# Optimization experiments

Hardware: AMD Instinct MI355X
Metric: run time of the kernel (lower is better)

The kernel has to match this reference:

```python
import jax, jax.numpy as jnp
from jax import lax

D_MODEL = 1024
BATCH = 8
SEQ = 2048
DEPTH = 1
DEC_BATCH = 128
DEC_SEQ = 4
PAST_LEN = 16384

N_META = 16
D_MIX = D_MODEL
D_TM = D_MIX // 2
TM_HEAD = 64
TM_HEADS = D_TM // TM_HEAD
DECAY_RANK = 64
AAA_RANK = 64
GATE_RANK = 128
D_TM_PROJ = 3 * D_TM + DECAY_RANK + AAA_RANK + GATE_RANK
D_LRU = D_MIX - D_TM
LRU_BLOCKS = 8
LRU_BLOCK = D_LRU // LRU_BLOCKS
LRU_CONV_W = 4
LRU_C = 8.0
D_IN_PROJ = D_TM_PROJ + 2 * D_LRU
D_FF = 3 * D_MODEL
FFN_CONV_W = 3
EPS = 1e-6
GN_EPS = 64e-5


def _rms(x, g):
    xf = x.astype(jnp.float32)
    y = xf * lax.rsqrt(jnp.mean(xf * xf, -1, keepdims=True) + EPS)
    return (y * g.astype(jnp.float32)).astype(x.dtype)


def _causal_dwconv(x, buf, w, b):
    width = w.shape[0]
    seq = x.shape[1]
    xc = jnp.concatenate([buf.astype(x.dtype), x], axis=1)
    y = b + xc[:, 0:seq] * w[0]
    for j in range(1, width):
        y = y + xc[:, j:j + seq] * w[j]
    return y.astype(x.dtype), xc[:, seq:]


def _rwkv7(u, shift_buf, s0, mu, w0, w_up, a0, a_up, g_up, k_k, k_a, r_k, gn_g, gn_b):
    f32 = jnp.float32
    bsz, seq = u.shape[0], u.shape[1]
    prev = jnp.concatenate([shift_buf[:, None].astype(u.dtype), u[:, :-1]], axis=1)
    um = (u + (prev - u) * mu).astype(f32)
    cuts = [D_TM, 2 * D_TM, 3 * D_TM, 3 * D_TM + DECAY_RANK, 3 * D_TM + DECAY_RANK + AAA_RANK]
    r, k, v, xw, xa, xg = jnp.split(um, cuts, axis=-1)
    w_log = -jax.nn.softplus(-(w0 + jnp.tanh(xw) @ w_up)) - 0.5
    decay = jnp.exp(-jnp.exp(w_log))
    a = jax.nn.sigmoid(a0 + xa @ a_up)
    g = jax.nn.sigmoid(xg) @ g_up
    kk = k * k_k
    k = k * (1.0 + (a - 1.0) * k_a)
    heads = lambda t: t.astype(f32).reshape(bsz, seq, TM_HEADS, TM_HEAD)
    rh, kh, vh, dh, ah, kkh = map(heads, (r, k, v, decay, a, kk))
    kkh = kkh * lax.rsqrt(jnp.maximum(jnp.sum(kkh * kkh, -1, keepdims=True), 1e-24))

    def step(s, inp):
        r_t, d_t, k_t, v_t, kk_t, a_t = inp
        s_kk = jnp.einsum('bhvk,bhk->bhv', s, kk_t)
        s = (s * d_t[:, :, None, :]
             - s_kk[..., None] * (kk_t * a_t)[:, :, None, :]
             + v_t[..., None] * k_t[:, :, None, :])
        return s, jnp.einsum('bhvk,bhk->bhv', s, r_t)

    xs = tuple(jnp.moveaxis(t, 1, 0) for t in (rh, dh, kh, vh, kkh, ah))
    s_new, ys = lax.scan(step, s0.astype(f32), xs)
    y = jnp.moveaxis(ys, 0, 1)
    mean = jnp.mean(y, -1, keepdims=True)
    var = jnp.mean(jnp.square(y - mean), -1, keepdims=True)
    y = ((y - mean) * lax.rsqrt(var + GN_EPS)).reshape(bsz, seq, D_TM) * gn_g + gn_b
    bonus = (jnp.sum(rh * kh * r_k, -1, keepdims=True) * vh).reshape(bsz, seq, D_TM)
    out = (y + bonus) * g
    return out.astype(u.dtype), u[:, -1], s_new


def _rglru(xb, gate, conv_buf, h0, pos, conv_w, conv_b, wa, ba, wx, bx, lam, out_g):
    f32 = jnp.float32
    bsz, seq = xb.shape[0], xb.shape[1]
    xc, new_buf = _causal_dwconv(xb, conv_buf, conv_w, conv_b)
    xcf = xc.astype(f32)
    blocks = xcf.reshape(bsz, seq, LRU_BLOCKS, LRU_BLOCK)
    r_g = jax.nn.sigmoid(jnp.einsum('blhi,hij->blhj', blocks, wa).reshape(bsz, seq, D_LRU) + ba)
    i_g = jax.nn.sigmoid(jnp.einsum('blhi,hij->blhj', blocks, wx).reshape(bsz, seq, D_LRU) + bx)
    log_a = -LRU_C * r_g * jax.nn.softplus(-lam.astype(f32))
    a = jnp.exp(log_a)
    mult = jnp.where((pos == 0)[None, :, None], 1.0, jnp.sqrt(-jnp.expm1(2.0 * log_a)))
    b = xcf * i_g * mult
    b = b.at[:, 0].add(a[:, 0] * h0.astype(f32))

    def comb(l, r):
        return (l[0] * r[0], r[0] * l[1] + r[1])

    _, h = lax.associative_scan(comb, (a, b), axis=1)
    y = _rms(h * jax.nn.gelu(gate.astype(f32)), out_g)
    return y.astype(xb.dtype), new_buf, h[:, -1]


def _layer(x, pos, tm_shift, tm_wkv, lru_conv, lru_h, ffn_conv, w):
    (norm1_g, w_in, tm_mu, tm_w0, tm_w_up, tm_a0, tm_a_up, tm_g_up, tm_k_k, tm_k_a, tm_r_k,
     tm_gn_g, tm_gn_b, lru_conv_w, lru_conv_b, lru_wa, lru_ba, lru_wx, lru_bx, lru_lambda,
     lru_out_g, w_out, norm2_g, ffn_w_up, ffn_w_gate, ffn_conv_w, ffn_conv_b, ffn_w_down) = w
    xn = _rms(x, norm1_g)
    u = jnp.einsum('bld,de->ble', xn, w_in)
    u_tm, u_lx, u_lg = jnp.split(u, [D_TM_PROJ, D_TM_PROJ + D_LRU], axis=-1)
    y_tm, new_shift, new_wkv = _rwkv7(u_tm, tm_shift, tm_wkv, tm_mu, tm_w0, tm_w_up, tm_a0, tm_a_up,
                                      tm_g_up, tm_k_k, tm_k_a, tm_r_k, tm_gn_g, tm_gn_b)
    y_lru, new_lconv, new_h = _rglru(u_lx, u_lg, lru_conv, lru_h, pos, lru_conv_w, lru_conv_b,
                                     lru_wa, lru_ba, lru_wx, lru_bx, lru_lambda, lru_out_g)
    x = x + jnp.einsum('ble,ed->bld', jnp.concatenate([y_tm, y_lru], axis=-1), w_out)
    xn = _rms(x, norm2_g)
    up = jnp.einsum('bld,df->blf', xn, ffn_w_up)
    upc, new_fconv = _causal_dwconv(up, ffn_conv, ffn_conv_w, ffn_conv_b)
    hid = jax.nn.gelu(upc) * jnp.einsum('bld,df->blf', xn, ffn_w_gate)
    x = x + jnp.einsum('blf,fd->bld', hid, ffn_w_down)
    return x, (new_shift, new_wkv, new_lconv, new_h, new_fconv)


def setup_inputs(seed: int = 0) -> dict:
    key = jax.random.key(seed)
    ks = iter(jax.random.split(key, 48))
    nrm = lambda shape, scale: scale * jax.random.normal(next(ks), shape, jnp.float32)
    uni = lambda shape, lo, hi: jax.random.uniform(next(ks), shape, jnp.float32, lo, hi)
    a_init = uni((DEPTH, D_LRU), 0.9, 0.999) ** (1.0 / LRU_C)
    lam = jnp.log(a_init) - jnp.log1p(-a_init)
    return {
        'x_prompt': nrm((BATCH, SEQ, D_MODEL), 1.0),
        'x_sample': nrm((DEC_BATCH, DEC_SEQ, D_MODEL), 1.0),
        'state_tm_shift': nrm((DEPTH, DEC_BATCH, D_TM_PROJ), 1.0),
        'state_tm_wkv': nrm((DEPTH, DEC_BATCH, TM_HEADS, TM_HEAD, TM_HEAD), 0.1),
        'state_lru_conv': nrm((DEPTH, DEC_BATCH, LRU_CONV_W - 1, D_LRU), 1.0),
        'state_lru_h': nrm((DEPTH, DEC_BATCH, D_LRU), 0.5),
        'state_ffn_conv': nrm((DEPTH, DEC_BATCH, FFN_CONV_W - 1, D_FF), 1.0),
        'meta_tokens': nrm((N_META, D_MODEL), 1.0),
        'norm1_g': 1.0 + nrm((DEPTH, D_MODEL), 0.01),
        'w_in': nrm((DEPTH, D_MODEL, D_IN_PROJ), D_MODEL ** -0.5),
        'tm_mu': uni((DEPTH, D_TM_PROJ), 0.0, 1.0),
        'tm_w0': uni((DEPTH, D_TM), -6.0, 1.0),
        'tm_w_up': nrm((DEPTH, DECAY_RANK, D_TM), 0.1),
        'tm_a0': nrm((DEPTH, D_TM), 0.1),
        'tm_a_up': nrm((DEPTH, AAA_RANK, D_TM), 0.1),
        'tm_g_up': nrm((DEPTH, GATE_RANK, D_TM), GATE_RANK ** -0.5),
        'tm_k_k': 0.85 + nrm((DEPTH, D_TM), 0.02),
        'tm_k_a': 1.0 + nrm((DEPTH, D_TM), 0.02),
        'tm_r_k': nrm((DEPTH, TM_HEADS, TM_HEAD), 0.1),
        'tm_gn_g': 1.0 + nrm((DEPTH, D_TM), 0.01),
        'tm_gn_b': nrm((DEPTH, D_TM), 0.01),
        'lru_conv_w': nrm((DEPTH, LRU_CONV_W, D_LRU), LRU_CONV_W ** -0.5),
        'lru_conv_b': nrm((DEPTH, D_LRU), 0.01),
        'lru_wa': nrm((DEPTH, LRU_BLOCKS, LRU_BLOCK, LRU_BLOCK), LRU_BLOCK ** -0.5),
        'lru_ba': nrm((DEPTH, D_LRU), 0.1),
        'lru_wx': nrm((DEPTH, LRU_BLOCKS, LRU_BLOCK, LRU_BLOCK), LRU_BLOCK ** -0.5),
        'lru_bx': nrm((DEPTH, D_LRU), 0.1),
        'lru_lambda': lam,
        'lru_out_g': 1.0 + nrm((DEPTH, D_LRU), 0.01),
        'w_out': nrm((DEPTH, D_MIX, D_MODEL), D_MIX ** -0.5),
        'norm2_g': 1.0 + nrm((DEPTH, D_MODEL), 0.01),
        'ffn_w_up': nrm((DEPTH, D_MODEL, D_FF), D_MODEL ** -0.5),
        'ffn_w_gate': nrm((DEPTH, D_MODEL, D_FF), D_MODEL ** -0.5),
        'ffn_conv_w': nrm((DEPTH, FFN_CONV_W, D_FF), FFN_CONV_W ** -0.5),
        'ffn_conv_b': nrm((DEPTH, D_FF), 0.01),
        'ffn_w_down': nrm((DEPTH, D_FF, D_MODEL), D_FF ** -0.5),
        'norm_f_g': 1.0 + nrm((D_MODEL,), 0.01),
    }


def reference(x_prompt, x_sample, state_tm_shift, state_tm_wkv, state_lru_conv, state_lru_h,
              state_ffn_conv, meta_tokens, norm1_g, w_in, tm_mu, tm_w0, tm_w_up, tm_a0, tm_a_up,
              tm_g_up, tm_k_k, tm_k_a, tm_r_k, tm_gn_g, tm_gn_b, lru_conv_w, lru_conv_b, lru_wa,
              lru_ba, lru_wx, lru_bx, lru_lambda, lru_out_g, w_out, norm2_g, ffn_w_up, ffn_w_gate,
              ffn_conv_w, ffn_conv_b, ffn_w_down, norm_f_g):
    f32 = jnp.float32
    bsz = x_prompt.shape[0]
    xp = jnp.concatenate(
        [jnp.broadcast_to(meta_tokens[None].astype(x_prompt.dtype), (bsz, N_META, D_MODEL)), x_prompt],
        axis=1)
    xs = x_sample
    pos_p = jnp.arange(xp.shape[1])
    pos_s = PAST_LEN + jnp.arange(xs.shape[1])
    z_shift = jnp.zeros((bsz, D_TM_PROJ), xp.dtype)
    z_wkv = jnp.zeros((bsz, TM_HEADS, TM_HEAD, TM_HEAD), f32)
    z_lconv = jnp.zeros((bsz, LRU_CONV_W - 1, D_LRU), xp.dtype)
    z_h = jnp.zeros((bsz, D_LRU), f32)
    z_fconv = jnp.zeros((bsz, FFN_CONV_W - 1, D_FF), xp.dtype)
    p_states = [[] for _ in range(5)]
    s_states = [[] for _ in range(5)]
    for l in range(DEPTH):
        w = (norm1_g[l], w_in[l], tm_mu[l], tm_w0[l], tm_w_up[l], tm_a0[l], tm_a_up[l], tm_g_up[l],
             tm_k_k[l], tm_k_a[l], tm_r_k[l], tm_gn_g[l], tm_gn_b[l], lru_conv_w[l], lru_conv_b[l],
             lru_wa[l], lru_ba[l], lru_wx[l], lru_bx[l], lru_lambda[l], lru_out_g[l], w_out[l],
             norm2_g[l], ffn_w_up[l], ffn_w_gate[l], ffn_conv_w[l], ffn_conv_b[l], ffn_w_down[l])
        xp, ps = _layer(xp, pos_p, z_shift, z_wkv, z_lconv, z_h, z_fconv, w)
        xs, ss = _layer(xs, pos_s, state_tm_shift[l], state_tm_wkv[l], state_lru_conv[l],
                        state_lru_h[l], state_ffn_conv[l], w)
        for i in range(5):
            p_states[i].append(ps[i])
            s_states[i].append(ss[i])
    y_prompt = _rms(xp, norm_f_g)[:, N_META:]
    y_sample = _rms(xs, norm_f_g)
    p_tm_shift, p_tm_wkv, p_lru_conv, p_lru_h, p_ffn_conv = [jnp.stack(s) for s in p_states]
    s_tm_shift, s_tm_wkv, s_lru_conv, s_lru_h, s_ffn_conv = [jnp.stack(s) for s in s_states]
    return (y_prompt, y_sample, p_tm_shift, p_tm_wkv, p_lru_conv, p_lru_h, p_ffn_conv,
            s_tm_shift, s_tm_wkv, s_lru_conv, s_lru_h, s_ffn_conv)
```

## Files before the change

### kernel.hip

```cpp
#include <hip/hip_runtime.h>
#include <hip/hip_cooperative_groups.h>
#include <cstdio>
#include <cstdint>
#include <cmath>
__device__ __forceinline__ int my_tid() { int t = threadIdx.x; asm volatile("" : "+v"(t)); return t; }
namespace pg8 {
#define PG8_LAS __attribute__((address_space(3)))
typedef unsigned short bf16_t;
typedef short bf16x8 __attribute__((ext_vector_type(8)));
typedef float f32x4 __attribute__((ext_vector_type(4)));
typedef unsigned u32x4 __attribute__((ext_vector_type(4)));
constexpr int BM = 256, BK = 64, HALF = 128, HTB = HALF * BK * 2  , STAGE_BYTES = 8 * HTB, NXCD = 8, WGM = 8;

__host__ __device__ __forceinline__ int lds_byte(int r, int c) { const int st = (r >> 4) * 2 + (c >> 5), rr = r & 15, cc = c & 31, ob = rr * 64 + cc * 2; return st * 1024 + (ob ^ (((ob >> 9) & 1) << 5)); }
__host__ __device__ __forceinline__ void stage_rc(int b, int& R, int& C) { const int st = b / 1024, sb = b % 1024, swz = sb ^ (((sb >> 9) & 1) << 5); R = (st >> 1) * 16 + swz / 64; C = (st & 1) * 32 + (swz % 64) / 2; }
__host__ __device__ __forceinline__ int perm32(int rho) { const int n = rho >> 4, i = rho & 15; return 8 * (i >> 2) + 4 * n + (i & 3); }

struct Unit { int pm, pn, ko, nt; };
struct Gemm { const bf16_t* A; const bf16_t* Bt; int M, N, K; };

struct StaticOrder {
    int nM, nN, nwg, G, c, ntk;
    __host__ __device__ void init(int M, int N, int G_, int c_, int K_) { nM = M / BM; nN = N / BM; nwg = nM * nN; G = G_; c = c_; ntk = K_ / BK; }
    __host__ __device__ bool next(int i, Unit& u) const {
// ... 196 lines not shown
    if (row < R_SAMPLE) { r.kind = 0; r.b = row >> 11; r.t = (row & 2047) + NMETA; }
    else if (row < R_META) { r.kind = 1; r.b = (row - R_SAMPLE) >> 2; r.t = (row - R_SAMPLE) & 3; }
    else if (row < R_END) { r.kind = 2; r.b = 0; r.t = row - R_META; }
    else { r.kind = 3; r.b = 0; r.t = 0; }
    return r;
}
__device__ __forceinline__ int prompt_row(int b, int t) { return t < NMETA ? R_META + t : b * SEQ + t - NMETA; }
__device__ __forceinline__ int row_back(const RowInfo& ri, int row, int j) {
    const int tt = ri.t - j; if (tt < 0) return -1;
    if (ri.kind == 1) return row - j;
    return prompt_row(ri.b, tt);
}
__device__ __forceinline__ void unpack8(const u32x4 w, float (&f)[8]) {
    f[0] = lo16(w.x); f[1] = hi16(w.x); f[2] = lo16(w.y); f[3] = hi16(w.y); f[4] = lo16(w.z); f[5] = hi16(w.z); f[6] = lo16(w.w); f[7] = hi16(w.w);
}
__device__ __forceinline__ void ld8f(const float* p, float (&f)[8]) { const f32x4 a = *(const f32x4*)p, b = *(const f32x4*)(p + 4); f[0] = a.x; f[1] = a.y; f[2] = a.z; f[3] = a.w; f[4] = b.x; f[5] = b.y; f[6] = b.z; f[7] = b.w; }
__device__ __forceinline__ u32x4 pack8(const float (&o)[8]) { u32x4 w; w.x = pk2(o[0], o[1]); w.y = pk2(o[2], o[3]); w.z = pk2(o[4], o[5]); w.w = pk2(o[6], o[7]); return w; }
__device__ __forceinline__ float row_rs(const float* ssq, int row) {
    const f32x4* p = (const f32x4*)(ssq + (size_t)row * 16); const f32x4 a = p[0], b = p[1], c = p[2], d = p[3];
    const float s = ((a.x + a.y) + (a.z + a.w)) + ((b.x + b.y) + (b.z + b.w)) + ((c.x + c.y) + (c.z + c.w)) + ((d.x + d.y) + (d.z + d.w));
    return __builtin_amdgcn_rsqf(s * (1.f / 1024.f) + EPS);
}

#define EPI_ROW(ai, m) (u.pm * 256 + (ai) * 128 + wr * 64 + (m) * 16 + fr)
#define EPI_COL(bj) (u.pn * 256 + (bj) * 128 + wc * 32 + 8 * fq)
struct EpiX1 {
    static constexpr bool PERM = true, AFTER_DRAIN = false;
    const float* __restrict__ xp; const float* __restrict__ xs; const float* __restrict__ meta; float* __restrict__ x1; bf16* __restrict__ x1b; float* __restrict__ ssq;
    __device__ __forceinline__ void operator()(const f32x4 (&acc)[2][2][4][2], const pg8::Unit& u, int wr, int wc, int fr, int fq) const {
#pragma unroll
        for (int ai = 0; ai < 2; ++ai)
#pragma unroll
            for (int m = 0; m < 4; ++m) {
                const int row = EPI_ROW(ai, m);
                const float* res = row < R_SAMPLE ? xp + (size_t)row * D : row < R_META ? xs + (size_t)(row - R_SAMPLE) * D : row < R_END ? meta + (size_t)(row - R_META) * D : nullptr;
                float s = 0.f;
#pragma unroll
                for (int bj = 0; bj < 2; ++bj) {
                    const int col = EPI_COL(bj);
                    f32x4 v0 = acc[ai][bj][m][0], v1 = acc[ai][bj][m][1];
                    if (res) { v0 += *(const f32x4*)(res + col); v1 += *(const f32x4*)(res + col + 4); }
                    if (row >= R_SAMPLE && row < M_MAIN) { *(f32x4*)(x1 + (size_t)row * D + col) = v0; *(f32x4*)(x1 + (size_t)row * D + col + 4) = v1; }
                    u32x4 w; w.x = pk2(v0.x, v0.y); w.y = pk2(v0.z, v0.w); w.z = pk2(v1.x, v1.y); w.w = pk2(v1.z, v1.w);
                    *(u32x4*)(x1b + (size_t)row * D + col) = w;
                    s += (v0.x * v0.x + v0.y * v0.y) + (v0.z * v0.z + v0.w * v0.w) + (v1.x * v1.x + v1.y * v1.y) + (v1.z * v1.z + v1.w * v1.w);
                }
                s += __shfl_xor(s, 16); s += __shfl_xor(s, 32);
                if (fq == 0) ssq[(size_t)row * 16 + u.pn * 4 + wc] = s;
            }
    }
};
struct EpiUp {
    static constexpr bool PERM = true, AFTER_DRAIN = false;
    const float* __restrict__ ssq; bf16* __restrict__ up; float* __restrict__ pffn; float* __restrict__ sffn;
    __device__ __forceinline__ void operator()(const f32x4 (&acc)[2][2][4][2], const pg8::Unit& u, int wr, int wc, int fr, int fq) const {
#pragma unroll
        for (int ai = 0; ai < 2; ++ai)
#pragma unroll
            for (int m = 0; m < 4; ++m) {
                const int row = EPI_ROW(ai, m);
                const float rs = row_rs(ssq, row);
                const RowInfo ri = row_info(row);
                float* st = nullptr;
                if (ri.kind == 0 && ri.t >= TP - 2) st = pffn + ((size_t)ri.b * 2 + (ri.t - (TP - 2))) * DFF;
                else if (ri.kind == 1 && ri.t >= 2) st = sffn + ((size_t)ri.b * 2 + (ri.t - 2)) * DFF;
#pragma unroll
                for (int bj = 0; bj < 2; ++bj) {
                    const int col = EPI_COL(bj);
                    const f32x4 v0 = acc[ai][bj][m][0] * rs, v1 = acc[ai][bj][m][1] * rs;
                    u32x4 w; w.x = pk2(v0.x, v0.y); w.y = pk2(v0.z, v0.w); w.z = pk2(v1.x, v1.y); w.w = pk2(v1.z, v1.w);
                    *(u32x4*)(up + (size_t)row * DFF + col) = w;
                    if (st) { *(f32x4*)(st + col) = v0; *(f32x4*)(st + col + 4) = v1; }
                }
            }
    }
};
struct EpiGate {
    static constexpr bool PERM = true, AFTER_DRAIN = false;
    const float* ssq; const bf16* up; const float* stf; const float* cw; const float* cb; bf16* hid;
    __device__ __forceinline__ void operator()(const f32x4 (&acc)[2][2][4][2], const pg8::Unit& u, int wr, int wc, int fr, int fq) const {
#pragma unroll
        for (int ai = 0; ai < 2; ++ai)
#pragma unroll
            for (int m = 0; m < 4; ++m) {
                const int row = EPI_ROW(ai, m);
                const float rs = row_rs(ssq, row);
                const RowInfo ri = row_info(row);
                const int r1 = row_back(ri, row, 1), r2 = row_back(ri, row, 2);
#pragma unroll
                for (int bj = 0; bj < 2; ++bj) {
                    const int col = EPI_COL(bj);
                    float g[8], u0[8], p1[8], p2[8];
                    { const f32x4 v0 = acc[ai][bj][m][0] * rs, v1 = acc[ai][bj][m][1] * rs; g[0] = v0.x; g[1] = v0.y; g[2] = v0.z; g[3] = v0.w; g[4] = v1.x; g[5] = v1.y; g[6] = v1.z; g[7] = v1.w; }
                    unpack8(*(const u32x4*)(up + (size_t)row * DFF + col), u0);
                    if (r1 >= 0) unpack8(*(const u32x4*)(up + (size_t)r1 * DFF + col), p1);
                    else if (ri.kind == 1) { const float* s = stf + ((size_t)ri.b * 2 + (1 + ri.t)) * DFF + col; const f32x4 a = *(const f32x4*)s, b = *(const f32x4*)(s + 4);
                        p1[0] = a.x; p1[1] = a.y; p1[2] = a.z; p1[3] = a.w; p1[4] = b.x; p1[5] = b.y; p1[6] = b.z; p1[7] = b.w; }
                    else {
#pragma unroll
                        for (int i = 0; i < 8; ++i) p1[i] = 0.f; }
                    if (r2 >= 0) unpack8(*(const u32x4*)(up + (size_t)r2 * DFF + col), p2);
                    else if (ri.kind == 1) { const float* s = stf + ((size_t)ri.b * 2 + ri.t) * DFF + col; const f32x4 a = *(const f32x4*)s, b = *(const f32x4*)(s + 4);
                        p2[0] = a.x; p2[1] = a.y; p2[2] = a.z; p2[3] = a.w; p2[4] = b.x; p2[5] = b.y; p2[6] = b.z; p2[7] = b.w; }
                    else {
#pragma unroll
                        for (int i = 0; i < 8; ++i) p2[i] = 0.f; }
                    float o[8];
#pragma unroll
                    for (int h = 0; h < 2; ++h) {
                        const f32x4 w0 = *(const f32x4*)(cw + col + 4 * h), w1 = *(const f32x4*)(cw + DFF + col + 4 * h), w2 = *(const f32x4*)(cw + 2 * DFF + col + 4 * h), bb = *(const f32x4*)(cb + col + 4 * h);
#pragma unroll
                        for (int i = 0; i < 4; ++i) { const int e = 4 * h + i; const float c = bb[i] + w0[i] * p2[e] + w1[i] * p1[e] + w2[i] * u0[e]; o[e] = gelu_tanh(c) * g[e]; }
                    }
                    u32x4 w; w.x = pk2(o[0], o[1]); w.y = pk2(o[2], o[3]); w.z = pk2(o[4], o[5]); w.w = pk2(o[6], o[7]);
                    *(u32x4*)(hid + (size_t)row * DFF + col) = w;
                }
            }
    }
};
struct EpiDown {
    static constexpr bool PERM = true, AFTER_DRAIN = false;
    float* __restrict__ x; const bf16* __restrict__ x1b;
    __device__ __forceinline__ void operator()(const f32x4 (&acc)[2][2][4][2], const pg8::Unit& u, int wr, int wc, int fr, int fq) const {
        const bool part = u.nt != DFF / 64;
#pragma unroll
        for (int ai = 0; ai < 2; ++ai)
#pragma unroll
            for (int m = 0; m < 4; ++m) {
                const int row = EPI_ROW(ai, m);
#pragma unroll
                for (int bj = 0; bj < 2; ++bj) {
                    const int col = EPI_COL(bj);
                    float* p = x + (size_t)row * D + col;
                    if (part) {
#pragma unroll
                        for (int i = 0; i < 4; ++i) { unsafeAtomicAdd(p + i, acc[ai][bj][m][0][i]); unsafeAtomicAdd(p + 4 + i, acc[ai][bj][m][1][i]); }
                    } else {
                        float r8[8]; unpack8(*(const u32x4*)(x1b + (size_t)row * D + col), r8);
                        const f32x4 v0 = acc[ai][bj][m][0] + (f32x4){r8[0], r8[1], r8[2], r8[3]}, v1 = acc[ai][bj][m][1] + (f32x4){r8[4], r8[5], r8[6], r8[7]};
                        *(f32x4*)p = v0; *(f32x4*)(p + 4) = v1;
                    }
                }
            }
    }
};
struct DownOrder {
    pg8::StaticOrder base; int G, c;
    __device__ void init(int G_, int c_) { base.init(R_SAMPLE, D, G_, c_, DFF); G = G_; c = c_; }
    __device__ bool next(int i, pg8::Unit& u) const {
        const int nb = (256 - c + G - 1) / G;
        if (i < nb) return base.next(i, u);
        const int j = (i - nb) * G + c; if (j >= 48) return false;
        u.pm = 64 + j / 24; u.pn = (j / 6) % 4; u.ko = (j % 6) * 512; u.nt = 8; return true;
    }
    __device__ __forceinline__ void a_ready(const pg8::Unit&) const {}
    __device__ __forceinline__ void done(const pg8::Unit&) const {}
};
struct EpiPlain {
    static constexpr bool PERM = true, AFTER_DRAIN = false;
    bf16* O; int ldc;
    __device__ __forceinline__ void operator()(const f32x4 (&acc)[2][2][4][2], const pg8::Unit& u, int wr, int wc, int fr, int fq) const {
#pragma unroll
        for (int ai = 0; ai < 2; ++ai)
#pragma unroll
            for (int m = 0; m < 4; ++m) {
                const int row = EPI_ROW(ai, m);
#pragma unroll
                for (int bj = 0; bj < 2; ++bj) {
                    const int col = EPI_COL(bj);
                    const f32x4 v0 = acc[ai][bj][m][0], v1 = acc[ai][bj][m][1];
                    u32x4 w; w.x = pk2(v0.x, v0.y); w.y = pk2(v0.z, v0.w); w.z = pk2(v1.x, v1.y); w.w = pk2(v1.z, v1.w);
                    *(u32x4*)(O + (size_t)row * ldc + col) = w;
                }
            }
    }
};

#define XB_TMO      128
#define XB_XCNT(j)  (256  + 64 * (j))
#define XB_XSUB(j)  (1280 + 64 * (j))
#define XB_XGEN(j)  (2304 + 64 * (j))
#define XB_TOP      3328
#define XB_TOPGEN   3392
#define XCD_BAR_WORDS 3456
#define XB_SPIN_CAP (1u << 22)
__device__ __forceinline__ unsigned xb_ld(unsigned* p)              { return __hip_atomic_load(p, __ATOMIC_RELAXED, __HIP_MEMORY_SCOPE_AGENT); }
__device__ __forceinline__ unsigned xb_add(unsigned* p, unsigned v) { return __hip_atomic_fetch_add(p, v, __ATOMIC_RELAXED, __HIP_MEMORY_SCOPE_AGENT); }
__device__ __forceinline__ unsigned xb_xcc_id() { return (unsigned)__builtin_amdgcn_s_getreg((3 << 11) | 20) & 0xFu; }
#define XB_SPIN(cond, bar) do { unsigned _sp = 0; while (cond) { __builtin_amdgcn_s_sleep(1); \
    if ((++_sp & 255u) == 0u) { if (xb_ld(&(bar)[XB_TMO])) break; if (_sp > XB_SPIN_CAP) { atomicAdd(&(bar)[XB_TMO], 1u); break; } } } } while (0)
struct XcdBarrier { unsigned* bar; unsigned x; volatile LAS unsigned* st; };
__device__ __forceinline__ XcdBarrier xcd_barrier_post(unsigned* bar, volatile LAS unsigned* st) {
    XcdBarrier b; b.bar = bar; b.x = xb_xcc_id(); b.st = st;
    if (threadIdx.x == 0) (void)xb_add(&bar[XB_XCNT(b.x)], 1u);
    return b;
}
__device__ __forceinline__ void xcd_barrier_complete(unsigned* bar, unsigned x, unsigned& nloc, unsigned& nx) {
    const unsigned G = gridDim.x * gridDim.y * gridDim.z;
    unsigned sum, cnt, mine, sp = 0u;
    for (;;) {
        sum = 0u; cnt = 0u; mine = 0u;
#pragma unroll
        for (unsigned j = 0; j < 16; ++j) { const unsigned c = xb_ld(&bar[XB_XCNT(j)]); sum += c; cnt += (c > 0u) ? 1u : 0u; mine = (j == x) ? c : mine; }
        if (sum == G) break;
        __builtin_amdgcn_s_sleep(1);
        if ((++sp & 255u) == 0u) { if (xb_ld(&bar[XB_TMO])) break; if (sp > XB_SPIN_CAP) { atomicAdd(&bar[XB_TMO], 1u); break; } }
    }
    nloc = mine > 0u ? mine : 1u; nx = cnt > 0u ? cnt : 1u;
}
__device__ __forceinline__ void xcd_barrier(const XcdBarrier& b) {
    asm volatile("s_waitcnt vmcnt(0)" ::: "memory");
    __syncthreads();
    if (threadIdx.x == 0) {
        unsigned* bar = b.bar;
        __builtin_amdgcn_s_waitcnt(0);
        unsigned nloc = b.st[0], nx = b.st[1];
        if (nloc == 0u) { xcd_barrier_complete(bar, b.x, nloc, nx); b.st[0] = nloc; b.st[1] = nx; }
        const unsigned old = xb_add(&bar[XB_XSUB(b.x)], 1u);
        const unsigned gen = old / nloc;
        if (old + 1u == (gen + 1u) * nloc) {
            __builtin_amdgcn_fence(__ATOMIC_RELEASE, "agent");
            asm volatile("s_waitcnt vmcnt(0)" ::: "memory");
            const unsigned og = xb_add(&bar[XB_TOP], 1u);
            const unsigned tg = og / nx;
            if (og + 1u == (tg + 1u) * nx) xb_add(&bar[XB_TOPGEN], 1u);
            else XB_SPIN(xb_ld(&bar[XB_TOPGEN]) == tg, bar);
            __builtin_amdgcn_fence(__ATOMIC_ACQUIRE, "agent");
            xb_add(&bar[XB_XGEN(b.x)], 1u);
            asm volatile("s_waitcnt vmcnt(0)" ::: "memory");
        } else {
            XB_SPIN(xb_ld(&bar[XB_XGEN(b.x)]) == gen, bar);
            __builtin_amdgcn_fence(__ATOMIC_ACQUIRE, "agent");
            asm volatile("s_waitcnt vmcnt(0)" ::: "memory");
        }
    }
    __syncthreads();
}

__device__ __forceinline__ void p0_transpose_item(const float* W, int K, int N, bf16* WT, const float* ksc, LAS float* scr, int item, int lane) {
    const int nblk = N / 32, kb = item / nblk, nb = item % nblk, k0 = 64 * kb, n0 = 32 * nb;
#pragma unroll
    for (int i = 0; i < 32; ++i) { const int kk = 2 * i + (lane >> 5); float v = W[(size_t)(k0 + kk) * N + n0 + (lane & 31)]; if (ksc) v *= ksc[k0 + kk]; scr[kk * 33 + (lane & 31)] = v; }
    asm volatile("s_waitcnt lgkmcnt(0)" ::: "memory");
    const int c = lane & 7;
#pragma unroll
    for (int j = 0; j < 4; ++j) { const int n = (lane >> 3) + 8 * j; const LAS float* s = scr + (8 * c) * 33 + n;
        u32x4 o; o.x = pk2(s[0 * 33], s[1 * 33]); o.y = pk2(s[2 * 33], s[3 * 33]); o.z = pk2(s[4 * 33], s[5 * 33]); o.w = pk2(s[6 * 33], s[7 * 33]);
        *(u32x4*)(WT + (size_t)(n0 + n) * K + k0 + 8 * c) = o; }
    asm volatile("s_waitcnt lgkmcnt(0)" ::: "memory");
}
__device__ __forceinline__ void phase_p0(const Args& A, LAS unsigned char* lds, int G) {
    const int tid = my_tid(), lane = tid & 63, wave = tid >> 6;
    LAS float* scr = (LAS float*)(lds + wave * 16384);
    const int gw = blockIdx.x * 8 + wave, NGW = G * 8;
    unsigned char* ws = A.ws;
    constexpr int I_IN = 16 * 88, I_OUT = 16 * 32, I_UPI = 16 * 96, I_DN = 48 * 32, NIT = I_IN + I_OUT + 2 * I_UPI + I_DN;
    for (int it = gw; it < NIT; it += NGW) {
        int r = it;
        if (r < I_IN) { p0_transpose_item(A.in[I_WIN], D, DIN, (bf16*)(ws + WS_WIN), nullptr, scr, r, lane); continue; } r -= I_IN;
        if (r < I_OUT) { p0_transpose_item(A.in[I_WOUT], D, D, (bf16*)((unsigned char*)A.out + DO_WOUT), nullptr, scr, r, lane); continue; } r -= I_OUT;
        if (r < I_UPI) { p0_transpose_item(A.in[I_FUP], D, DFF, (bf16*)(ws + WS_WUP), A.in[I_N2G], scr, r, lane); continue; } r -= I_UPI;
        if (r < I_UPI) { p0_transpose_item(A.in[I_FGATE], D, DFF, (bf16*)(ws + WS_WGATE), A.in[I_N2G], scr, r, lane); continue; } r -= I_UPI;
        p0_transpose_item(A.in[I_FDOWN], DFF, D, (bf16*)(ws + WS_WDOWN), nullptr, scr, r, lane);
    }
    const int gt = blockIdx.x * 512 + tid, NGT = G * 512;
    { bf16* BA = (bf16*)(ws + WS_BA); const float* wup = A.in[I_WUP]; const float* aup = A.in[I_AUP]; const float* gup = A.in[I_GUP];
      for (int e = gt; e < 1536 * 256; e += NGT) { const int n = e >> 8, k = e & 255; float v = 0.f;
          if (n < 512) { if (k < 64) v = wup[k * 512 + n]; }
          else if (n < 1024) { if (k >= 64 && k < 128) v = aup[(k - 64) * 512 + n - 512]; }
          else { if (k >= 128) v = gup[(k - 128) * 512 + n - 1024]; }
          BA[e] = (bf16)f2bf(v); } }
    { bf16* BB = (bf16*)(ws + WS_BB); const float* wa = A.in[I_LWA]; const float* wx = A.in[I_LWX];
      for (int e = gt; e < 1024 * 512; e += NGT) { const int n = e >> 9, k = e & 511, nn = n & 511, h = nn >> 6, j = nn & 63; float v = 0.f;
          if ((k >> 6) == h) { const float* Wm = n < 512 ? wa : wx; v = Wm[(h * 64 + (k & 63)) * 64 + j]; }
          BB[e] = (bf16)f2bf(v); } }
    bf16* XN = (bf16*)(ws + WS_XN); const float* g1 = A.in[I_N1G];
    f32x4 gv[4];
#pragma unroll
    for (int j = 0; j < 4; ++j) gv[j] = ((const f32x4*)g1)[lane + 64 * j];
#pragma unroll 2
    for (int row = gw; row < MP; row += NGW) {
        const float* src = row < R_SAMPLE ? A.in[I_XP] + (size_t)row * D : row < R_META ? A.in[I_XS] + (size_t)(row - R_SAMPLE) * D : row < R_END ? A.in[I_META] + (size_t)(row - R_META) * D : nullptr;
        u32x2* o = (u32x2*)(XN + (size_t)row * D);
        if (!src) {
#pragma unroll
            for (int j = 0; j < 4; ++j) o[lane + 64 * j] = (u32x2){0u, 0u};
            continue; }
        f32x4 v[4]; float s = 0.f;
#pragma unroll
        for (int j = 0; j < 4; ++j) { v[j] = ((const f32x4*)src)[lane + 64 * j]; s += (v[j].x * v[j].x + v[j].y * v[j].y) + (v[j].z * v[j].z + v[j].w * v[j].w); }
        const float rs = __builtin_amdgcn_rsqf(wave_sum(s) * (1.f / D) + EPS);
#pragma unroll
        for (int j = 0; j < 4; ++j) { const f32x4 g = gv[j];
            o[lane + 64 * j] = (u32x2){pk2(v[j].x * rs * g.x, v[j].y * rs * g.y), pk2(v[j].z * rs * g.z, v[j].w * rs * g.w)}; }
    }
}

__device__ __forceinline__ void phase_e1(const Args& A, int G) {
    const int tid = my_tid(), lane = tid & 63, wave = tid >> 6;
    const int gw = blockIdx.x * 8 + wave, NGW = G * 8;
    unsigned char* ws = A.ws;
    const bf16* __restrict__ U = (const bf16*)(ws + WS_U); bf16* __restrict__ AP = (bf16*)(ws + WS_AP); bf16* __restrict__ XC = (bf16*)(ws + WS_XC);
    const float* mu = A.in[I_MU]; const float* sts = A.in[I_STS]; const float* slc = A.in[I_SLC]; const float* lcw = A.in[I_LCW]; const float* lcb = A.in[I_LCB];
#pragma unroll 4
    for (int row = gw; row < MP; row += NGW) {
        bf16* ap = AP + (size_t)row * 256; bf16* xc = XC + (size_t)row * 512;
// ... 183 lines not shown
        const u32x2 wr_ = *(const u32x2*)(U + (size_t)row * DIN + h * 64 + 4 * ks);
        const f32x4 ur4 = (f32x4){lo16(wr_.x), hi16(wr_.x), lo16(wr_.y), hi16(wr_.y)};
        const float uv = bf2f(U[(size_t)row * DIN + 1024 + h * 64 + v]);
        f32x4 pr4; float pv;
        if (t > 0) { const u32x2 w = *(const u32x2*)(U + (size_t)(row - 1) * DIN + h * 64 + 4 * ks); pr4 = (f32x4){lo16(w.x), hi16(w.x), lo16(w.y), hi16(w.y)}; pv = bf2f(U[(size_t)(row - 1) * DIN + 1024 + h * 64 + v]); }
        else { pr4 = *(const f32x4*)(sts + (size_t)b * DTMP + h * 64 + 4 * ks); pv = sts[(size_t)b * DTMP + 1024 + h * 64 + v]; }
        o[t].r = ur4 + (pr4 - ur4) * mr4; o[t].v = uv + (pv - uv) * mv; o[t].nka = -(o[t].kk * a4);
    }
}
__device__ __forceinline__ void sample_finish(int task, int rl, int ks, f32x4 S, const StepOps (&o)[DS], float* __restrict__ Y, float* __restrict__ out) {
    const int bh = task >> 4, rg = task & 15, b = bh >> 3, h = bh & 7, v = 4 * rg + rl;
#pragma unroll
    for (int t = 0; t < DS; ++t) { const float y = scan_step(S, o[t]); if (ks == 0) Y[(size_t)(R_SAMPLE + 4 * b + t) * 512 + h * 64 + v] = y; }
    *(f32x4*)(out + O_SWKV + ((size_t)bh * 64 + v) * 64 + 4 * ks) = S;
}
__device__ __forceinline__ void phase_m2(const Args& A, LAS unsigned char* lds, int G) {
    const int tid = my_tid(), lane = tid & 63, wave = tid >> 6;
    unsigned char* ws = A.ws;
    const bf16* __restrict__ U = (const bf16*)(ws + WS_U); const bf16* __restrict__ REC = (const bf16*)(ws + WS_REC); float* __restrict__ Y = (float*)(ws + WS_Y);
    const float* LTOT = (const float*)((unsigned char*)A.out + DO_LTOT); float* CARRY = (float*)((unsigned char*)A.out + DO_CARRY);
    const float* mu = A.in[I_MU];
    for (int b = blockIdx.x; b < NB; b += G) {
        const int c = tid; float carry = LTOT[((size_t)512 * 2 + 1) * 512 + c];
        float Pv[64], Hv[64];
#pragma unroll
        for (int i = 0; i < 64; ++i) { const int un = b * 64 + i; Pv[i] = LTOT[((size_t)un * 2 + 0) * 512 + c]; Hv[i] = LTOT[((size_t)un * 2 + 1) * 512 + c]; }
#pragma unroll
        for (int i = 0; i < 64; ++i) { CARRY[((size_t)b * 64 + i) * 512 + c] = carry; carry = Pv[i] * carry + Hv[i]; }
        A.out[O_PLH + (size_t)b * 512 + c] = carry;
    }
    const int ks = lane & 15, rl = lane >> 4;
    for (int item = blockIdx.x; item < 256; item += G) {
        const int bh = item >> 2, q = item & 3, b = bh >> 3, h = bh & 7;
        int k = tid & 63, sub = (tid >> 6) & 3;
        asm volatile("" : "+v"(k), "+v"(sub));
        const float mu_r = mu[h * 64 + k], mu_v = mu[1024 + h * 64 + k];
        const int wv = wave & 3, vrow = 16 * q + 4 * wv + rl;
        f32x4 S = (f32x4){0.f, 0.f, 0.f, 0.f};
        const bool first_item = item == (int)blockIdx.x;
        Raw raw[8];
        LAS float* buf0 = (LAS float*)lds; LAS float* buf1 = (LAS float*)(lds + 50688); LAS float* ybuf = (LAS float*)(lds + 101376) + wv * 132;
        __syncthreads();
        if (wave >= 4) { m2_load(raw, REC, U, b, h, 0, 16, k, sub); m2_store(raw, buf0, mu_r, mu_v, k, sub, 16); m2_load(raw, REC, U, b, h, 16, 32, k, sub); }
        __syncthreads();
        for (int blk = 0; blk < 65; ++blk) {
            const int t0 = blk == 0 ? 0 : 16 + 32 * (blk - 1), ns = blk == 0 ? 16 : 32;
            if (wave >= 4) {
                const int jt = blk >> 2; int task = (int)blockIdx.x * 4 + (wave - 4) + G * 4 * jt;
                asm volatile("" : "+v"(task));
                const bool do_task = first_item && (blk & 3) == 0 && jt < 16 && task < DB * NH * 16;
                f32x4 Sc; StepOps oc[DS];
                if (do_task) sample_load(task, rl, ks, Sc, oc, REC, U, A.in[I_SWKV], A.in[I_STS], mu);
                if (blk + 1 < 65) m2_store(raw, (blk & 1) ? buf0 : buf1, mu_r, mu_v, k, sub, 32);
                if (blk + 2 < 65) m2_load(raw, REC, U, b, h, 16 + 32 * (blk + 1), 32, k, sub);
                if (do_task) sample_finish(task, rl, ks, Sc, oc, Y, A.out);
            } else {
                const LAS float* buf = (blk & 1) ? buf1 : buf0;
                StepOps oa, ob; ops_load(oa, buf, ks, vrow);
                float yp = 0.f;
                for (int s = 0; s < ns; s += 2) {
                    ops_load(ob, buf + (s + 1) * 384, ks, vrow);
                    scan_step2(S, oa, yp); ybuf[s * 4 + rl] = yp; yp = dot4(S, oa.r);
                    ops_load(oa, buf + (s + 2) * 384, ks, vrow);
                    scan_step2(S, ob, yp); ybuf[(s + 1) * 4 + rl] = yp; yp = dot4(S, ob.r);
                }
                yp = allsum16(yp); ybuf[ns * 4 + rl] = yp;
                if (ks < ns) Y[(size_t)prompt_row(b, t0 + ks) * 512 + h * 64 + vrow] = ybuf[(ks + 1) * 4 + rl];
                if (ks + 16 < ns) Y[(size_t)prompt_row(b, t0 + ks + 16) * 512 + h * 64 + vrow] = ybuf[(ks + 17) * 4 + rl];
            }
            __syncthreads();
        }
        if (wave < 4) *(f32x4*)(A.out + O_PWKV + ((size_t)(b * 8 + h) * 64 + vrow) * 64 + 4 * ks) = S;
    }
    for (int task = G * 4 * 16 + blockIdx.x * 8 + wave; task < DB * NH * 16; task += G * 8) {
        f32x4 Sc; StepOps oc[DS];
        sample_load(task, rl, ks, Sc, oc, REC, U, A.in[I_SWKV], A.in[I_STS], mu);
        sample_finish(task, rl, ks, Sc, oc, Y, A.out);
    }
}

__device__ __forceinline__ void phase_m3(const Args& A, int G) {
    const int tid = my_tid(), lane = tid & 63, wave = tid >> 6;
    const int gw = blockIdx.x * 8 + wave, NGW = G * 8;
    unsigned char* ws = A.ws;
    const bf16* __restrict__ U = (const bf16*)(ws + WS_U); const bf16* __restrict__ GA = (const bf16*)((unsigned char*)A.out + DO_GA); const bf16* __restrict__ LRU = (const bf16*)(ws + WS_LRU);
    const float* __restrict__ Y = (const float*)(ws + WS_Y); const float* __restrict__ CARRY = (const float*)((unsigned char*)A.out + DO_CARRY); const float* __restrict__ BON = (const float*)((unsigned char*)A.out + DO_BON);
    bf16* __restrict__ MIX = (bf16*)(ws + WS_MIX);
    const float* sts = A.in[I_STS];
    const int c = 8 * lane, h = lane >> 3;
    float mv[8], gg[8], gb[8], og[8];
    ld8f(A.in[I_MU] + 1024 + c, mv); ld8f(A.in[I_GNG] + c, gg); ld8f(A.in[I_GNB] + c, gb); ld8f(A.in[I_LOG] + c, og);
#pragma unroll 3
    for (int row = gw; row < MP; row += NGW) {
        bf16* mo = MIX + (size_t)row * D;
        const RowInfo ri = row_info(row);
        if (ri.kind == 3) { ((u32x4*)mo)[lane] = (u32x4){0u, 0u, 0u, 0u}; ((u32x4*)mo)[64 + lane] = (u32x4){0u, 0u, 0u, 0u}; continue; }
        const int r1 = row_back(ri, row, 1);
        float y[8], uv[8], pv[8], g[8], hv[8], pp[8], gt[8], cr[8];
        ld8f(Y + (size_t)row * 512 + c, y);
        unpack8(*(const u32x4*)(U + (size_t)row * DIN + 1024 + c), uv);
        unpack8(*(const u32x4*)(GA + (size_t)row * 1536 + 1024 + c), g);
        unpack8(*(const u32x4*)(LRU + (size_t)row * 1024 + c), hv); unpack8(*(const u32x4*)(LRU + (size_t)row * 1024 + 512 + c), pp);
        unpack8(*(const u32x4*)(U + (size_t)row * DIN + DTMP + 512 + c), gt);
        const float bon = BON[(size_t)row * 8 + h];
        if (r1 >= 0) unpack8(*(const u32x4*)(U + (size_t)r1 * DIN + 1024 + c), pv);
        else if (ri.kind == 1) ld8f(sts + (size_t)ri.b * DTMP + 1024 + c, pv);
        else {
#pragma unroll
            for (int i = 0; i < 8; ++i) pv[i] = 0.f; }
        if (ri.kind == 0) ld8f(CARRY + ((size_t)ri.b * 64 + ((row & 2047) >> 5)) * 512 + c, cr);
        else {
#pragma unroll
            for (int i = 0; i < 8; ++i) cr[i] = 0.f; }
        float s = 0.f;
#pragma unroll
        for (int i = 0; i < 8; ++i) s += y[i];
        const float mean = sum8(s) * (1.f / 64.f);
        float q = 0.f;
#pragma unroll
        for (int i = 0; i < 8; ++i) { y[i] -= mean; q += y[i] * y[i]; }
        const float rstd = __builtin_amdgcn_rsqf(sum8(q) * (1.f / 64.f) + GN_EPS);
        float o[8];
#pragma unroll
        for (int i = 0; i < 8; ++i) { const float vv = uv[i] + (pv[i] - uv[i]) * mv[i]; o[i] = (y[i] * rstd * gg[i] + gb[i] + bon * vv) * g[i]; }
        *(u32x4*)(mo + c) = pack8(o);
        float z[8], s2 = 0.f;
#pragma unroll
        for (int i = 0; i < 8; ++i) { z[i] = (hv[i] + pp[i] * cr[i]) * gelu_tanh(gt[i]); s2 += z[i] * z[i]; }
        const float rs = __builtin_amdgcn_rsqf(wave_sum(s2) * (1.f / 512.f) + EPS);
#pragma unroll
        for (int i = 0; i < 8; ++i) o[i] = z[i] * rs * og[i];
        *(u32x4*)(mo + 512 + c) = pack8(o);
    }
}

__device__ __forceinline__ void phase_final(const Args& A, int G) {
    const int tid = my_tid(), lane = tid & 63, wave = tid >> 6;
    const int gw = blockIdx.x * 8 + wave, NGW = G * 8;
    const float* gf = A.in[I_NFG];
    f32x4 g[4];
#pragma unroll
    for (int j = 0; j < 4; ++j) g[j] = ((const f32x4*)gf)[lane + 64 * j];
    for (int row = gw; row < M_MAIN; row += NGW) {
        f32x4* p = (f32x4*)(A.out + (size_t)row * D);
        f32x4 v[4]; float s = 0.f;
#pragma unroll
        for (int j = 0; j < 4; ++j) { v[j] = p[lane + 64 * j]; s += (v[j].x * v[j].x + v[j].y * v[j].y) + (v[j].z * v[j].z + v[j].w * v[j].w); }
        const float rs = __builtin_amdgcn_rsqf(wave_sum(s) * (1.f / D) + EPS);
#pragma unroll
        for (int j = 0; j < 4; ++j) p[lane + 64 * j] = v[j] * rs * g[j];
    }
}

namespace cg = cooperative_groups;
__global__ void __launch_bounds__(512, 2) mk_fwd(Args args) {
    extern __shared__ __attribute__((aligned(16))) unsigned char lds_raw[];
    LAS unsigned char* lds = (LAS unsigned char*)lds_raw;
    const int G = gridDim.x, tid = threadIdx.x;
    volatile LAS unsigned* MISC = (volatile LAS unsigned*)(lds + 131072 + 320);
    if (tid < 64) ((LAS unsigned*)(lds + 131072))[tid + 64] = 0u, ((LAS unsigned*)(lds + 131072))[tid] = 0u;
    __syncthreads();
    const int lo = args.ph_lo, hi = args.ph_hi;
    XcdBarrier bar; bar.bar = (unsigned*)(args.ws + WS_CTL) + 4096; bar.x = 0; bar.st = nullptr;
    if (hi - lo > 1) bar = xcd_barrier_post((unsigned*)(args.ws + WS_CTL) + 4096, MISC + 8);
    if (lo < 0) cg::this_grid().sync();
#define IN(k) (lo <= (k) && (k) < hi)
#define SEAM(k) do { if (IN(k) && IN((k) + 1)) xcd_barrier(bar); } while (0)
    unsigned char* ws = args.ws; unsigned char* ob = (unsigned char*)args.out;
    if (IN(0)) { phase_p0(args, lds, G); } SEAM(0);
    if (IN(1)) { pg8::Gemm g{(const bf16*)(ws + WS_XN), (const bf16*)(ws + WS_WIN), MP, DIN, D}; pg8::StaticOrder S; S.init(MP, DIN, G, (int)blockIdx.x, D);
        EpiPlain E{(bf16*)(ws + WS_U), DIN}; pg8::gemm_phase<EpiPlain, pg8::StaticOrder, true, true>(lds, g, S, E); } SEAM(1);
    if (IN(2)) { phase_e1(args, G); } SEAM(2);
    if (IN(3)) {
        { pg8::Gemm g{(const bf16*)(ws + WS_AP), (const bf16*)(ws + WS_BA), MP, 1536, 256}; pg8::StaticOrder S; S.init(MP, 1536, G, (int)blockIdx.x, 256);
          EpiPlain E{(bf16*)(ob + DO_GA), 1536}; pg8::gemm_phase<EpiPlain, pg8::StaticOrder, true, true>(lds, g, S, E); }
        { pg8::Gemm g{(const bf16*)(ws + WS_XC), (const bf16*)(ws + WS_BB), MP, 1024, 512}; pg8::StaticOrder S; S.init(MP, 1024, G, (int)((blockIdx.x + 96u) % (unsigned)G), 512);
          EpiPlain E{(bf16*)(ws + WS_GB), 1024}; pg8::gemm_phase<EpiPlain, pg8::StaticOrder, true, true>(lds, g, S, E); }
    } SEAM(3);
    if (IN(4)) { phase_e2(args, G); } SEAM(4);
    if (IN(5)) { phase_m2(args, lds, G); } SEAM(5);
    if (IN(6)) { phase_m3(args, G); } SEAM(6);
    if (IN(7)) { pg8::Gemm g{(const bf16*)(ws + WS_MIX), (const bf16*)(ob + DO_WOUT), MP, D, D}; pg8::StaticOrder S; S.init(MP, D, G, (int)blockIdx.x, D);
        EpiX1 E{args.in[I_XP], args.in[I_XS], args.in[I_META], args.out, (bf16*)(ws + WS_X1B), (float*)(ws + WS_SSQ1)};
        pg8::gemm_phase<EpiX1, pg8::StaticOrder, true, true>(lds, g, S, E); } SEAM(7);
    if (IN(8)) { pg8::Gemm g{(const bf16*)(ws + WS_X1B), (const bf16*)(ws + WS_WUP), MP, DFF, D}; pg8::StaticOrder S; S.init(MP, DFF, G, (int)blockIdx.x, D);
        EpiUp E{(const float*)(ws + WS_SSQ1), (bf16*)(ws + WS_UP), args.out + O_PFC, args.out + O_SFC};
        pg8::gemm_phase<EpiUp, pg8::StaticOrder, true, true>(lds, g, S, E); } SEAM(8);
    if (IN(9)) { pg8::Gemm g{(const bf16*)(ws + WS_X1B), (const bf16*)(ws + WS_WGATE), M_MAIN, DFF, D}; pg8::StaticOrder S; S.init(M_MAIN, DFF, G, (int)blockIdx.x, D);
        EpiGate E{(const float*)(ws + WS_SSQ1), (const bf16*)(ws + WS_UP), args.in[I_SFC], args.in[I_FCW], args.in[I_FCB], (bf16*)(ws + WS_HID)};
        pg8::gemm_phase<EpiGate, pg8::StaticOrder, true, true>(lds, g, S, E); } SEAM(9);
    if (IN(10)) { pg8::Gemm g{(const bf16*)(ws + WS_HID), (const bf16*)(ws + WS_WDOWN), M_MAIN, D, DFF}; DownOrder S; S.init(G, (int)blockIdx.x);
        EpiDown E{args.out, (const bf16*)(ws + WS_X1B)};
        pg8::gemm_phase<EpiDown, DownOrder, true, true>(lds, g, S, E); } SEAM(10);
    if (IN(11)) { phase_final(args, G); }
#undef IN
#undef SEAM
}

extern "C" void kernel_launch(void* const* d_in, const int* in_sizes, int n_in, void* d_out, int out_size, void* d_ws, size_t ws_size, hipStream_t stream) {
    static int grid = 0;
    if (grid == 0) {
        if (n_in != N_IN || (size_t)out_size != O_END || ws_size < 256 * MiB) { fprintf(stderr, "kernel_launch: unexpected shapes n_in %d out %d ws %zu\n", n_in, out_size, ws_size); grid = -1; return; }
        int dev = 0, cus = 0, per_cu = 0;
        (void)hipGetDevice(&dev); (void)hipDeviceGetAttribute(&cus, hipDeviceAttributeMultiprocessorCount, dev);
        if (hipFuncSetAttribute((const void*)mk_fwd, hipFuncAttributeMaxDynamicSharedMemorySize, LDS_BYTES) != hipSuccess) { fprintf(stderr, "kernel_launch: hipFuncSetAttribute failed\n"); grid = -1; return; }
        if (hipOccupancyMaxActiveBlocksPerMultiprocessor(&per_cu, (const void*)mk_fwd, 512, LDS_BYTES) != hipSuccess || per_cu < 1) per_cu = 1;
        (void)hipGetLastError();
        grid = cus > 0 ? cus : 256;
    }
    if (grid < 0) return;
    Args a{};
    for (int i = 0; i < N_IN; ++i) a.in[i] = (const float*)d_in[i];
    a.out = (float*)d_out; a.ws = (unsigned char*)d_ws;
#if MK_ONE_LAUNCH
    (void)hipMemsetAsync((char*)d_ws + WS_CTL, 0, CTL_ZERO_BYTES, stream);
    a.ph_lo = 0; a.ph_hi = NPH;
    void* kargs[] = {&a};
    hipError_t e = hipLaunchCooperativeKernel((const void*)mk_fwd, dim3(grid), dim3(512), kargs, LDS_BYTES, stream);
    if (e != hipSuccess) fprintf(stderr, "cooperative launch failed: %s (grid %d)\n", hipGetErrorString(e), grid);
#else
    for (int ph = 0; ph < NPH; ++ph) for (int rep = 0; rep < 1 + ((MK_REP_MASK >> ph) & 1); ++rep) { a.ph_lo = ph; a.ph_hi = ph + 1; hipLaunchKernelGGL(mk_fwd, dim3(grid), dim3(512), LDS_BYTES, stream, a); }
#endif
}
```

Baseline: 1.216 ms.

## Move sample-row gate GEMM tiles into up-projection phase to fill idle blocks

The gate GEMM for the sample rows (tile rows 64-65) is moved into phase 8, where otherwise idle blocks compute it alongside the up-projection. A new epilogue stashes the RMS-scaled gate values into the hidden buffer. After the main gate GEMM in phase 9, a separate elementwise pass applies the causal conv, GELU and gate multiply for the sample rows. The aim is to shrink the phase 9 tail and balance load across blocks, at the cost of an extra global read/write pass over the sample hidden rows and a hardcoded block offset when the grid is 256.

```diff
diff --git a/kernel.hip b/kernel.hip
--- a/kernel.hip
+++ b/kernel.hip
@@ -372,6 +372,35 @@
         if (i < nb) return base.next(i, u);
         const int j = (i - nb) * G + c; if (j >= 48) return false;
         u.pm = 64 + j / 24; u.pn = (j / 6) % 4; u.ko = (j % 6) * 512; u.nt = 8; return true;
+    }
+    __device__ __forceinline__ void a_ready(const pg8::Unit&) const {}
+    __device__ __forceinline__ void done(const pg8::Unit&) const {}
+};
+struct EpiStash {
+    static constexpr bool PERM = true, AFTER_DRAIN = false;
+    const float* __restrict__ ssq; bf16* __restrict__ hid;
+    __device__ __forceinline__ void operator()(const f32x4 (&acc)[2][2][4][2], const pg8::Unit& u, int wr, int wc, int fr, int fq) const {
+#pragma unroll
+        for (int ai = 0; ai < 2; ++ai)
+#pragma unroll
+            for (int m = 0; m < 4; ++m) {
+                const int row = EPI_ROW(ai, m);
+                const float rs = row_rs(ssq, row);
+#pragma unroll
+                for (int bj = 0; bj < 2; ++bj) {
+                    const int col = EPI_COL(bj);
+                    const f32x4 v0 = acc[ai][bj][m][0] * rs, v1 = acc[ai][bj][m][1] * rs;
+                    u32x4 w; w.x = pk2(v0.x, v0.y); w.y = pk2(v0.z, v0.w); w.z = pk2(v1.x, v1.y); w.w = pk2(v1.z, v1.w);
+                    *(u32x4*)(hid + (size_t)row * DFF + col) = w;
+                }
+            }
+    }
+};
+struct TailOrder {
+    int G, c;
+    __device__ bool next(int i, pg8::Unit& u) const {
+        const int j = i * G + c - (G == 256 ? 36 : 0); if (j < 0 || j >= 24) return false;
+        u.pm = 64 + j / 12; u.pn = j % 12; u.ko = 0; u.nt = D / 64; return true;
     }
     __device__ __forceinline__ void a_ready(const pg8::Unit&) const {}
     __device__ __forceinline__ void done(const pg8::Unit&) const {}
@@ -861,6 +890,23 @@
     }
 }
 
+__device__ __forceinline__ void phase_gate_fix(const Args& A, int G) {
+    const int tid = my_tid(), gt = blockIdx.x * 512 + tid, NGT = G * 512;
+    const bf16* __restrict__ up = (const bf16*)(A.ws + WS_UP); bf16* hid = (bf16*)(A.ws + WS_HID);
+    const float* __restrict__ stf = A.in[I_SFC]; const float* __restrict__ cw = A.in[I_FCW]; const float* __restrict__ cb = A.in[I_FCB];
+    for (int g = gt; g < DB * DS * (DFF / 8); g += NGT) {
+        const int row = R_SAMPLE + g / (DFF / 8), col = (g % (DFF / 8)) * 8, t = row & 3, sb = (row - R_SAMPLE) >> 2;
+        float gs[8], u0[8], p1[8], p2[8], w0[8], w1[8], w2[8], bb[8], o[8];
+        unpack8(*(const u32x4*)(hid + (size_t)row * DFF + col), gs); unpack8(*(const u32x4*)(up + (size_t)row * DFF + col), u0);
+        if (t >= 1) unpack8(*(const u32x4*)(up + (size_t)(row - 1) * DFF + col), p1); else ld8f(stf + ((size_t)sb * 2 + 1) * DFF + col, p1);
+        if (t >= 2) unpack8(*(const u32x4*)(up + (size_t)(row - 2) * DFF + col), p2); else ld8f(stf + ((size_t)sb * 2 + t) * DFF + col, p2);
+        ld8f(cw + col, w0); ld8f(cw + DFF + col, w1); ld8f(cw + 2 * DFF + col, w2); ld8f(cb + col, bb);
+#pragma unroll
+        for (int e = 0; e < 8; ++e) o[e] = gelu_tanh(bb[e] + w0[e] * p2[e] + w1[e] * p1[e] + w2[e] * u0[e]) * gs[e];
+        *(u32x4*)(hid + (size_t)row * DFF + col) = pack8(o);
+    }
+}
+
 namespace cg = cooperative_groups;
 __global__ void __launch_bounds__(512, 2) mk_fwd(Args args) {
     extern __shared__ __attribute__((aligned(16))) unsigned char lds_raw[];
@@ -894,10 +940,12 @@
         pg8::gemm_phase<EpiX1, pg8::StaticOrder, true, true>(lds, g, S, E); } SEAM(7);
     if (IN(8)) { pg8::Gemm g{(const bf16*)(ws + WS_X1B), (const bf16*)(ws + WS_WUP), MP, DFF, D}; pg8::StaticOrder S; S.init(MP, DFF, G, (int)blockIdx.x, D);
         EpiUp E{(const float*)(ws + WS_SSQ1), (bf16*)(ws + WS_UP), args.out + O_PFC, args.out + O_SFC};
-        pg8::gemm_phase<EpiUp, pg8::StaticOrder, true, true>(lds, g, S, E); } SEAM(8);
-    if (IN(9)) { pg8::Gemm g{(const bf16*)(ws + WS_X1B), (const bf16*)(ws + WS_WGATE), M_MAIN, DFF, D}; pg8::StaticOrder S; S.init(M_MAIN, DFF, G, (int)blockIdx.x, D);
+        pg8::gemm_phase<EpiUp, pg8::StaticOrder, true, true>(lds, g, S, E);
+        { pg8::Gemm g2{(const bf16*)(ws + WS_X1B), (const bf16*)(ws + WS_WGATE), MP, DFF, D}; TailOrder S2{G, (int)blockIdx.x};
+          EpiStash E2{(const float*)(ws + WS_SSQ1), (bf16*)(ws + WS_HID)}; pg8::gemm_phase<EpiStash, TailOrder, true, true>(lds, g2, S2, E2); } } SEAM(8);
+    if (IN(9)) { pg8::Gemm g{(const bf16*)(ws + WS_X1B), (const bf16*)(ws + WS_WGATE), R_SAMPLE, DFF, D}; pg8::StaticOrder S; S.init(R_SAMPLE, DFF, G, (int)blockIdx.x, D);
         EpiGate E{(const float*)(ws + WS_SSQ1), (const bf16*)(ws + WS_UP), args.in[I_SFC], args.in[I_FCW], args.in[I_FCB], (bf16*)(ws + WS_HID)};
-        pg8::gemm_phase<EpiGate, pg8::StaticOrder, true, true>(lds, g, S, E); } SEAM(9);
+        pg8::gemm_phase<EpiGate, pg8::StaticOrder, true, true>(lds, g, S, E); phase_gate_fix(args, G); } SEAM(9);
     if (IN(10)) { pg8::Gemm g{(const bf16*)(ws + WS_HID), (const bf16*)(ws + WS_WDOWN), M_MAIN, D, DFF}; DownOrder S; S.init(G, (int)blockIdx.x);
         EpiDown E{args.out, (const bf16*)(ws + WS_X1B)};
         pg8::gemm_phase<EpiDown, DownOrder, true, true>(lds, g, S, E); } SEAM(10);
```

Measured after the change: 1.190 ms. 2.1% less time.
